# Performance work log

Measured on AMD Instinct MI355X. Metric: run time of the kernel, lower is better.

Reference implementation:

```python
import jax, jax.numpy as jnp
from jax import lax
import numpy as np

D_MODEL = 1024
BATCH = 8
SEQ = 4096
DEPTH = 2

HEAD_DIM = 64
ROPE_THETA = 500000.0
PARTIAL_ROT = HEAD_DIM // 4
NORM_EPS = 1e-6
Q_BLOCK = 128

NSA_HEADS = 8
NSA_GROUPS = 2
NSA_REP = NSA_HEADS // NSA_GROUPS
CMP_LEN = 32
CMP_STRIDE = 16
CMP_HID = 4 * HEAD_DIM
SLC_LEN = 64
SLC_TOPK = 16
WIN = 512
NSA_Q_BLOCK = 32

FOX_HEADS = 8

MLA_HEADS = 8
MLA_Q_LORA = 384
MLA_KV_LORA = 256
MLA_NOPE = 64
MLA_ROPE = 32
MLA_V = 64

D_FF = 2816
CONV_W = 3

NSA_W = NSA_HEADS * HEAD_DIM
NSA_KV_W = NSA_GROUPS * HEAD_DIM
FOX_W = FOX_HEADS * HEAD_DIM
MLA_W = MLA_HEADS * MLA_V

IN_SIZES = (
    NSA_W,
    6 * NSA_KV_W,
    3 * NSA_HEADS,
    3 * FOX_W,
    FOX_HEADS,
    MLA_Q_LORA,
    MLA_KV_LORA,
    MLA_ROPE,
    3 * D_MODEL,
)
N_IN = NSA_W + 6 * NSA_KV_W + 3 * NSA_HEADS + 3 * FOX_W + FOX_HEADS + MLA_Q_LORA + MLA_KV_LORA + MLA_ROPE + 3 * D_MODEL


def rms_norm(x, g):
    xf = x.astype(jnp.float32)
    y = xf * lax.rsqrt(jnp.mean(xf * xf, axis=-1, keepdims=True) + NORM_EPS)
    return (y * g.astype(jnp.float32)).astype(x.dtype)


def rotary(x, positions, rot_dim):
    half = rot_dim // 2
    inv_freq = ROPE_THETA ** (-jnp.arange(half, dtype=jnp.float32) / half)
    ang = positions.astype(jnp.float32)[..., None] * inv_freq
    ang = ang.reshape(ang.shape[:2] + (1,) * (x.ndim - 3) + (half,))
    cos, sin = jnp.cos(ang), jnp.sin(ang)
    xr = x[..., :rot_dim].astype(jnp.float32)
    x1, x2 = xr[..., :half], xr[..., half:]
    rot = jnp.concatenate([x1 * cos - x2 * sin, x2 * cos + x1 * sin], axis=-1).astype(x.dtype)
    return jnp.concatenate([rot, x[..., rot_dim:]], axis=-1)


def masked_softmax(s, mask):
    s = jnp.where(mask, s.astype(jnp.float32), -jnp.inf)
    m = jnp.max(s, axis=-1, keepdims=True)
    m = jnp.where(jnp.isfinite(m), m, 0.0)
    p = jnp.exp(s - m)
    return p / jnp.maximum(jnp.sum(p, axis=-1, keepdims=True), 1e-30)


def causal_attention_blocked(q, k, v, scale, log_decay=None):
    B, S, H, _ = q.shape
    dv = v.shape[-1]
    k_pos = jnp.arange(S)
    F = None if log_decay is None else jnp.transpose(log_decay, (0, 2, 1))

    def block(i):
        t0 = i * Q_BLOCK
        qb = lax.dynamic_slice_in_dim(q, t0, Q_BLOCK, axis=1)
        s = jnp.einsum('bqhd,bshd->bhqs', qb, k).astype(jnp.float32) * scale
        if F is not None:
            fq = lax.dynamic_slice_in_dim(F, t0, Q_BLOCK, axis=2)
            s = s + fq[..., None] - F[:, :, None, :]
        q_pos = t0 + jnp.arange(Q_BLOCK)
        p = masked_softmax(s, k_pos[None, :] <= q_pos[:, None])
        return jnp.einsum('bhqs,bshd->bqhd', p.astype(v.dtype), v)

    out = lax.map(block, jnp.arange(S // Q_BLOCK))
    return jnp.moveaxis(out, 0, 1).reshape(B, S, H, dv)


def nsa_mixer(q, kv, gate_logits, positions, pe_k, w1_k, w2_k, pe_v, w1_v, w2_v):
    B, S, _ = q.shape
    G, R, Dh = NSA_GROUPS, NSA_REP, HEAD_DIM
    scale = Dh ** -0.5
    q = q.reshape(B, S, G, R, Dh)
    k_cmp, v_cmp, k_slc, v_slc, k_win, v_win = [t.reshape(B, S, G, Dh) for t in jnp.split(kv, 6, axis=-1)]

    n_cmp = (S - CMP_LEN) // CMP_STRIDE + 1
    blk_idx = CMP_STRIDE * np.arange(n_cmp)[:, None] + np.arange(CMP_LEN)[None, :]

    def compress(t, pe, w1, w2):
        blocks = t[:, blk_idx] + pe[:, None, :]
        blocks = jnp.transpose(blocks, (0, 1, 3, 2, 4)).reshape(B, n_cmp, G, CMP_LEN * Dh)
        return jax.nn.gelu(blocks @ w1) @ w2

    kc = compress(k_cmp, pe_k, w1_k, w2_k)
    vc = compress(v_cmp, pe_v, w1_v, w2_v)
    t_np = np.arange(S)
    cmp_end = CMP_STRIDE * np.arange(n_cmp) + CMP_LEN - 1
    s_cmp = jnp.einsum('bsgrd,bngd->bgrsn', q, kc).astype(jnp.float32) * scale
    p_cmp = masked_softmax(s_cmp, cmp_end[None, :] <= t_np[:, None])
    o_cmp = jnp.einsum('bgrsn,bngd->bsgrd', p_cmp.astype(vc.dtype), vc)

    n_slc = S // SLC_LEN
    c0 = CMP_STRIDE * np.arange(n_cmp)[:, None]
    s0 = SLC_LEN * np.arange(n_slc)[None, :]
    overlap = np.clip(np.minimum(c0 + CMP_LEN, s0 + SLC_LEN) - np.maximum(c0, s0), 0, None) / CMP_LEN
    imp = jnp.einsum('bgrsn,nj->bgsj', p_cmp, jnp.asarray(overlap, jnp.float32))
    cur = t_np // SLC_LEN
    j = np.arange(n_slc)
    forced = (j[None, :] == 0) | (j[None, :] == cur[:, None]) | (j[None, :] == cur[:, None] - 1)
    future = j[None, :] > cur[:, None]
    imp = jnp.where(forced, 1e9, jnp.where(future, -1e9, imp))
    n_top = min(SLC_TOPK, n_slc)
    _, sel = lax.top_k(imp, n_top)

    q_r = rotary(q, positions, PARTIAL_ROT)
    k_slc = rotary(k_slc, positions, PARTIAL_ROT)
    k_win = rotary(k_win, positions, PARTIAL_ROT)
    k_slc_b = jnp.transpose(k_slc.reshape(B, n_slc, SLC_LEN, G, Dh), (0, 3, 1, 2, 4))
    v_slc_b = jnp.transpose(v_slc.reshape(B, n_slc, SLC_LEN, G, Dh), (0, 3, 1, 2, 4))
    pad = ((0, 0), (WIN, 0), (0, 0), (0, 0))
    k_win_p = jnp.pad(k_win, pad)
    v_win_p = jnp.pad(v_win, pad)
    b_ix = jnp.arange(B)[:, None, None, None]
    g_ix = jnp.arange(G)[None, :, None, None]
    QB = NSA_Q_BLOCK

    def block(i):
        t0 = i * QB
        qb = lax.dynamic_slice_in_dim(q_r, t0, QB, axis=1)
        tq = t0 + jnp.arange(QB)
        idx = lax.dynamic_slice_in_dim(sel, t0, QB, axis=2)
        kg = k_slc_b[b_ix, g_ix, idx]
        vg = v_slc_b[b_ix, g_ix, idx]
        s = jnp.einsum('bqgrd,bgqnld->bgrqnl', qb, kg).astype(jnp.float32) * scale
        s_pos = idx[..., None] * SLC_LEN + jnp.arange(SLC_LEN)
        m_sel = (s_pos <= tq[None, None, :, None, None]).reshape(B, G, 1, QB, n_top * SLC_LEN)
        p = masked_softmax(s.reshape(B, G, R, QB, n_top * SLC_LEN), m_sel)
        o_s = jnp.einsum('bgrqk,bgqkd->bqgrd', p.astype(vg.dtype), vg.reshape(B, G, QB, n_top * SLC_LEN, Dh))
        kw = lax.dynamic_slice_in_dim(k_win_p, t0, QB + WIN, axis=1)
        vw = lax.dynamic_slice_in_dim(v_win_p, t0, QB + WIN, axis=1)
        s_w = jnp.einsum('bqgrd,bkgd->bgrqk', qb, kw).astype(jnp.float32) * scale
        kpos = t0 - WIN + jnp.arange(QB + WIN)
        diff = tq[:, None] - kpos[None, :]
        m_win = (kpos[None, :] >= 0) & (diff >= 0) & (diff < WIN)
        p_w = masked_softmax(s_w, m_win)
        o_w = jnp.einsum('bgrqk,bkgd->bqgrd', p_w.astype(vw.dtype), vw)
        return o_s, o_w

    o_slc, o_win = lax.map(block, jnp.arange(S // QB))
    o_slc = jnp.moveaxis(o_slc, 0, 1).reshape(B, S, G, R, Dh)
    o_win = jnp.moveaxis(o_win, 0, 1).reshape(B, S, G, R, Dh)
    g = jax.nn.sigmoid(gate_logits.astype(jnp.float32)).astype(q.dtype).reshape(B, S, G, R, 3)
    o = g[..., 0:1] * o_cmp + g[..., 1:2] * o_slc + g[..., 2:3] * o_win
    return o.reshape(B, S, NSA_W)


def fox_mixer(qkv, f_logits, b_forget):
    B, S, _ = qkv.shape
    q, k, v = [t.reshape(B, S, FOX_HEADS, HEAD_DIM) for t in jnp.split(qkv, 3, axis=-1)]
    log_f = jax.nn.log_sigmoid(f_logits.astype(jnp.float32) + b_forget.astype(jnp.float32))
    F = jnp.cumsum(log_f, axis=1)
    o = causal_attention_blocked(q, k, v, HEAD_DIM ** -0.5, F)
    return o.reshape(B, S, FOX_W)


def mla_mixer(c_q, c_kv, k_rope, positions, q_norm, w_uq, kv_norm, w_ukv):
    B, S, _ = c_q.shape
    H = MLA_HEADS
    q = (rms_norm(c_q, q_norm) @ w_uq).reshape(B, S, H, MLA_NOPE + MLA_ROPE)
    kv = (rms_norm(c_kv, kv_norm) @ w_ukv).reshape(B, S, H, MLA_NOPE + MLA_V)
    q_nope, q_pe = q[..., :MLA_NOPE], rotary(q[..., MLA_NOPE:], positions, MLA_ROPE)
    k_nope, v = kv[..., :MLA_NOPE], kv[..., MLA_NOPE:]
    k_pe = rotary(k_rope, positions, MLA_ROPE)
    qf = jnp.concatenate([q_nope, q_pe], axis=-1)
    kf = jnp.concatenate([k_nope, jnp.broadcast_to(k_pe[:, :, None, :], (B, S, H, MLA_ROPE))], axis=-1)
    o = causal_attention_blocked(qf, kf, v, (MLA_NOPE + MLA_ROPE) ** -0.5)
    return o.reshape(B, S, MLA_W)


def hybrid_mixer(x, positions, norm, w_in, b_forget, pe_k, w1_k, w2_k, pe_v, w1_v, w2_v,
                 q_norm, w_uq, kv_norm, w_ukv, w_br_nsa, w_br_fox, w_br_mla, w_out):
    B, S, D = x.shape
    h = rms_norm(x, norm)
    proj = h @ w_in
    (nsa_q, nsa_kv, nsa_g, fox_qkv, fox_f, mla_cq, mla_ckv, mla_kr, merge_g) = jnp.split(
        proj, np.cumsum(IN_SIZES)[:-1].tolist(), axis=-1)
    o_nsa = nsa_mixer(nsa_q, nsa_kv, nsa_g, positions, pe_k, w1_k, w2_k, pe_v, w1_v, w2_v)
    o_fox = fox_mixer(fox_qkv, fox_f, b_forget)
    o_mla = mla_mixer(mla_cq, mla_ckv, mla_kr, positions, q_norm, w_uq, kv_norm, w_ukv)
    gates = jax.nn.sigmoid(merge_g.astype(jnp.float32)).astype(x.dtype).reshape(B, S, 3, D)
    merged = (gates[:, :, 0] * (o_nsa @ w_br_nsa)
              + gates[:, :, 1] * (o_fox @ w_br_fox)
              + gates[:, :, 2] * (o_mla @ w_br_mla))
    return merged @ w_out


def conv_ffn(x, norm, w_up, conv_w, conv_b, w_down):
    S = x.shape[1]
    h = rms_norm(x, norm)
    u, v = jnp.split(h @ w_up, 2, axis=-1)
    up = jnp.pad(u, ((0, 0), (CONV_W - 1, 0), (0, 0)))
    uc = sum(conv_w[k] * up[:, k:k + S] for k in range(CONV_W)) + conv_b
    return (jax.nn.silu(uc) * v) @ w_down


def setup_inputs(seed: int = 0) -> dict:
    key = jax.random.key(seed)
    ks = jax.random.split(key, 32)
    f32 = jnp.float32
    L = DEPTH

    def nrm(i, shape, scale):
        return jax.random.normal(ks[i], shape, f32) * scale

    x = nrm(0, (BATCH, SEQ, D_MODEL), 1.0)
    positions = (jax.random.randint(ks[1], (BATCH, 1), 0, 1024, dtype=jnp.int32)
                 + jnp.arange(SEQ, dtype=jnp.int32)[None, :])
    return {
        "x": x,
        "positions": positions,
        "mix_norm": 1.0 + nrm(2, (L, D_MODEL), 0.02),
        "w_in": nrm(3, (L, D_MODEL, N_IN), D_MODEL ** -0.5),
        "b_forget": jax.random.uniform(ks[4], (L, FOX_HEADS), f32, 2.0, 6.0),
        "cmp_pe_k": nrm(5, (L, CMP_LEN, HEAD_DIM), 0.1),
# ... rest of the reference not shown
```

## Files before the change

### kernel.hip

```cpp
#include <hip/hip_runtime.h>
#include <hip/hip_cooperative_groups.h>
#include <stdint.h>
#include <stdio.h>
#include <type_traits>
namespace cg = cooperative_groups;

#ifndef ONE_LAUNCH
#define ONE_LAUNCH 1

#endif

#define DI __device__ __forceinline__
typedef unsigned short bf16_t;
typedef short bf16x8 __attribute__((ext_vector_type(8)));
typedef float f32x4 __attribute__((ext_vector_type(4)));
typedef float f32x16 __attribute__((ext_vector_type(16)));
typedef float f32x2 __attribute__((ext_vector_type(2)));
typedef __bf16 bfx2 __attribute__((ext_vector_type(2)));
typedef unsigned u32x4 __attribute__((ext_vector_type(4)));
typedef unsigned u32x2 __attribute__((ext_vector_type(2)));
typedef unsigned long long u64;

constexpr int T_ = 32768, S_ = 4096, NB_ = 8, D_ = 1024, DFF_ = 2816, NIN_ = 6592;
constexpr float EPS_ = 1e-6f;
// ... 568 lines not shown
    for (int s = 0; s < nsub; ++s) { const f32x4 a = score(s); mx = fmaxf(mx, fmaxf(fmaxf(a[0], a[1]), fmaxf(a[2], a[3]))); }
    mx = fmaxf(mx, __shfl_xor(mx, 16)); mx = fmaxf(mx, __shfl_xor(mx, 32));
    if (mx == -INFINITY) mx = 0.f;
    float sum = 0.f;
#pragma unroll 1
    for (int s = 0; s < nsub; ++s) { const f32x4 a = score(s); sum += (ex2(a[0] - mx) + ex2(a[1] - mx)) + (ex2(a[2] - mx) + ex2(a[3] - mx)); }
    sum += __shfl_xor(sum, 16); sum += __shfl_xor(sum, 32);
    const float inv = 1.f / fmaxf(sum, 1e-30f);
    f32x4 oacc[4];
#pragma unroll
    for (int j = 0; j < 4; ++j) oacc[j] = (f32x4){0.f, 0.f, 0.f, 0.f};
#pragma unroll
    for (int c = 0; c < 8; ++c) {
      asm volatile("" ::: "memory");
      if (2 * c < nsub) {
        f32x4 pa = score(2 * c), pb = {-INFINITY, -INFINITY, -INFINITY, -INFINITY};
        if (2 * c + 1 < nsub) pb = score(2 * c + 1);
#pragma unroll
        for (int r = 0; r < 4; ++r) { pa[r] = ex2(pa[r] - mx) * inv; pb[r] = ex2(pb[r] - mx) * inv; }
        impa[2 * c] += pa[0] + pa[1] + pa[2] + 0.5f * pa[3]; p3a[2 * c] += pa[3];
        impa[2 * c + 1] += pb[0] + pb[1] + pb[2] + 0.5f * pb[3]; p3a[2 * c + 1] += pb[3];
        const u32x4 pw = {pk2(pa[0], pa[1]), pk2(pa[2], pa[3]), pk2(pb[0], pb[1]), pk2(pb[2], pb[3])};
        const bf16x8 pf = __builtin_bit_cast(bf16x8, pw);
#pragma unroll
        for (int j = 0; j < 4; ++j) {
          const bf16_t* vr = vcs + (j * 16 + l15) * VC_LD + c * 32 + quad * 4;
          const u32x2 lo = *(const u32x2*)vr, hi = *(const u32x2*)(vr + 16);
          const u32x4 vw = {lo[0], lo[1], hi[0], hi[1]};
          oacc[j] = mfma16(__builtin_bit_cast(bf16x8, vw), pf, oacc[j]);
        }
      }
    }
    const float g0 = gts[head * 3 + 0];
    bf16_t* op = (bf16_t*)(p.ws + O_ONSA) + trow * 512 + head * 64 + quad * 4;
#pragma unroll
    for (int j = 0; j < 4; ++j) store4(op + j * 16, oacc[j], g0);
  }
  __syncthreads();
  float* myimp = imps + wid * 1024 + l15 * 64;
  const int cur = tq >> 6;
#pragma unroll
  for (int s = 0; s < 16; ++s) {
    const float up = __shfl(p3a[s], (lane + 48) & 63);
    const float up0 = s ? __shfl(p3a[s ? s - 1 : 0], (lane + 48) & 63) : 0.f;
    const float prev = quad ? up : up0;
    float v = impa[s] + 0.5f * prev;
    const int j = 4 * s + quad;
    if (j == 0 || j == cur || j == cur - 1) v = 1e9f; else if (j > cur) v = -1e9f;
    myimp[j] = v;
  }
  __syncthreads();
  u64* sel = (u64*)(p.ws + O_SEL) + (size_t)(b * 2 + g) * S_ + t0 + wid * 16;
#pragma unroll 1
  for (int q = 0; q < 16; ++q) {
    const float mine = imps[wid * 1024 + q * 64 + lane]; int rank = 0;
#pragma unroll
    for (int i = 0; i < 64; ++i) { const float v = __uint_as_float(__builtin_amdgcn_readlane(__float_as_uint(mine), i)); rank += (v > mine || (v == mine && i < lane)) ? 1 : 0; }
    const u64 m = __ballot(rank < 16);
    if (lane == 0) sel[q] = m;
  }
  __syncthreads();
}
constexpr int PC_ITEMS = NB_ * 2 * 32;
DI void phase_c(const Params& p, unsigned char* smem) { for (int it = blockIdx.x; it < PC_ITEMS; it += gridDim.x) cmp_item(p, it, smem); }

enum { M_FOX = 0, M_MLA = 1, M_WIN = 2, M_SLC = 3 };
template <int MODE> struct ACfg { static constexpr int DQK = MODE == M_MLA ? 96 : 64, KLD = DQK + 8, NKC = DQK / 8 * 64, KCH = (NKC + NTHR - 1) / NTHR, K_ELEMS = 64 * KLD, V_ELEMS = 64 * 72, STAGE = K_ELEMS + V_ELEMS + 128; };
struct AState { f32x16 o[2]; f32x16 mr; float m, l; };

template <int MODE>
DI void flash_pass(AState& st, const bf16x8* qf, u64 tmask, u64 wmask,
                   const bf16_t* kbase, size_t kld, const bf16_t* kpe, const bf16_t* vtbase, const float* fbias,
                   int tq, u64 mysel, bf16_t* smem) {
  typedef ACfg<MODE> C;
  const int tid = TIDX(), lane = tid & 63, l31 = lane & 31, half = lane >> 5;
  u32x4 rk[C::KCH], rv; float rf = 0.f;
  auto gload = [&](int j) {
    const int k0 = j * 64;
#pragma unroll
    for (int i = 0; i < C::KCH; ++i) {
      const int c = tid + NTHR * i;
      if (c < C::NKC) {
        if constexpr (MODE == M_MLA) { const int key = c / 12, dc = c % 12; rk[i] = dc < 8 ? *(const u32x4*)(kbase + (size_t)(k0 + key) * kld + dc * 8) : *(const u32x4*)(kpe + (size_t)(k0 + key) * 32 + (dc - 8) * 8); }
        else { const int key = c >> 3, dc = c & 7; rk[i] = *(const u32x4*)(kbase + (size_t)(k0 + key) * kld + dc * 8); }
      }
    }
    { const int d = tid >> 3, kc = tid & 7; rv = *(const u32x4*)(vtbase + (size_t)d * S_ + k0 + kc * 8); }
    if constexpr (MODE == M_FOX) { if (tid < 64) rf = fbias[k0 + tid]; }
  };
  auto sstore = [&](int buf) {
    bf16_t* Ks = smem + buf * C::STAGE; bf16_t* Vs = Ks + C::K_ELEMS;
#pragma unroll
    for (int i = 0; i < C::KCH; ++i) {
      const int c = tid + NTHR * i;
      if (c < C::NKC) {
        if constexpr (MODE == M_MLA) { const int key = c / 12, dc = c % 12; *(u32x4*)(Ks + key * C::KLD + dc * 8) = rk[i]; }
        else { const int key = c >> 3, dc = c & 7; *(u32x4*)(Ks + key * C::KLD + dc * 8) = rk[i]; }
      }
    }
    {
      const int d = tid >> 3, kc = tid & 7, cgp = kc >> 1, a = kc & 1;
      bf16_t* dst = Vs + d * 72 + cgp * 16 + 4 * a;
      *(u32x2*)dst = (u32x2){rv[0], rv[1]}; *(u32x2*)(dst + 8) = (u32x2){rv[2], rv[3]};
    }
    if constexpr (MODE == M_FOX) { if (tid < 64) ((float*)(Vs + C::V_ELEMS))[tid] = rf; }
  };
  u64 tm = tmask;
  if (tm == 0) return;
  int j = __builtin_ctzll(tm); tm &= tm - 1;
  gload(j); sstore(0); __syncthreads();
  int buf = 0;
  const int tmin = __builtin_amdgcn_readfirstlane(tq - l31), tmax = tmin + 31;
  while (true) {
    const int jn = tm ? __builtin_ctzll(tm) : -1; if (tm) tm &= tm - 1;
    if (jn >= 0) gload(jn);
    bool active = (wmask >> j) & 1;
    if constexpr (MODE == M_SLC) active = active && __any((mysel >> j) & 1);
    if (active) {
      const bf16_t* Ks = smem + buf * C::STAGE; const bf16_t* Vs = Ks + C::K_ELEMS;
      f32x16 s0 = st.mr, s1 = st.mr;
      const bf16_t* kr = Ks + l31 * C::KLD + half * 8;
#pragma unroll
      for (int ks = 0; ks < C::DQK / 16; ++ks) {
        s0 = mfma32(*(const bf16x8*)(kr + ks * 16), qf[ks], s0);
        s1 = mfma32(*(const bf16x8*)(kr + 32 * C::KLD + ks * 16), qf[ks], s1);
      }
      const int k0 = j * 64;
      if constexpr (MODE == M_FOX) {
        const float* fb = (const float*)(Vs + C::V_ELEMS) + 4 * half;
#pragma unroll
        for (int g4 = 0; g4 < 4; ++g4) {
          const f32x4 b0 = *(const f32x4*)(fb + 8 * g4), b1 = *(const f32x4*)(fb + 32 + 8 * g4);
#pragma unroll
          for (int r = 0; r < 4; ++r) { s0[4 * g4 + r] += b0[r]; s1[4 * g4 + r] += b1[r]; }
        }
      }
      bool need = k0 + 63 > tmin;
      if constexpr (MODE == M_WIN) need = need || (k0 <= tmax - 512);
      if constexpr (MODE == M_SLC) {
        if (!need) {
          const bool rsel = ((mysel >> j) & 1) != 0;
          if (!__all(rsel)) {
#pragma unroll
            for (int r = 0; r < 16; ++r) { s0[r] = rsel ? s0[r] : -INFINITY; s1[r] = rsel ? s1[r] : -INFINITY; }
          }
        }
      }
      if (need) {
        const bool rowok = MODE == M_SLC ? ((mysel >> j) & 1) != 0 : true;
#pragma unroll
        for (int r = 0; r < 16; ++r) {
          const int key = k0 + (r & 3) + 8 * (r >> 2) + 4 * half;
          bool ok0 = rowok && key <= tq, ok1 = rowok && key + 32 <= tq;
          if constexpr (MODE == M_WIN) { ok0 = ok0 && (tq - key < 512); ok1 = ok1 && (tq - key - 32 < 512); }
          s0[r] = ok0 ? s0[r] : -INFINITY; s1[r] = ok1 ? s1[r] : -INFINITY;
        }
      }
      int im = (int)0x80000000;
#pragma unroll
      for (int r = 0; r < 16; ++r) im = max(im, max(__float_as_int(s0[r]), __float_as_int(s1[r])));
      im = max(im, __shfl_xor(im, 32));
      constexpr int TBITS = 0x41200000;
      if (__any(im > TBITS)) {
        const float d = im > TBITS ? __int_as_float(im) : 0.f;
        const float a = ex2(-d);
#pragma unroll
        for (int r = 0; r < 16; ++r) { s0[r] -= d; s1[r] -= d; st.o[0][r] *= a; st.o[1][r] *= a; }
        st.l *= a; st.m += d;
#pragma unroll
        for (int r = 0; r < 16; ++r) st.mr[r] = -st.m;
      }
      float sum = 0.f;
#pragma unroll
      for (int r = 0; r < 16; ++r) { s0[r] = ex2(s0[r]); s1[r] = ex2(s1[r]); sum += s0[r] + s1[r]; }
      st.l += sum;
      const bf16_t* vr = Vs + l31 * 72 + half * 8;
#pragma unroll
      for (int c = 0; c < 4; ++c) {
        u32x4 pw;
        if (c < 2) pw = (u32x4){pk2(s0[8 * c + 0], s0[8 * c + 1]), pk2(s0[8 * c + 2], s0[8 * c + 3]), pk2(s0[8 * c + 4], s0[8 * c + 5]), pk2(s0[8 * c + 6], s0[8 * c + 7])};
        else pw = (u32x4){pk2(s1[8 * (c - 2) + 0], s1[8 * (c - 2) + 1]), pk2(s1[8 * (c - 2) + 2], s1[8 * (c - 2) + 3]), pk2(s1[8 * (c - 2) + 4], s1[8 * (c - 2) + 5]), pk2(s1[8 * (c - 2) + 6], s1[8 * (c - 2) + 7])};
        const bf16x8 pf = __builtin_bit_cast(bf16x8, pw);
        st.o[0] = mfma32(*(const bf16x8*)(vr + c * 16), pf, st.o[0]);
        st.o[1] = mfma32(*(const bf16x8*)(vr + 32 * 72 + c * 16), pf, st.o[1]);
      }
    }
    if (jn >= 0) sstore(buf ^ 1);
    __syncthreads();
    if (jn < 0) break;
    j = jn; buf ^= 1;
  }
}
DI void astate_init(AState& s) {
#pragma unroll
  for (int r = 0; r < 16; ++r) { s.o[0][r] = 0.f; s.o[1][r] = 0.f; }
#pragma unroll
  for (int r = 0; r < 16; ++r) s.mr[r] = 0.f;
  s.m = 0.f; s.l = 0.f;
}
DI u64 lowbits(int n) { return n >= 64 ? ~0ull : ((1ull << n) - 1ull); }

template <int MODE> DI void dense_attn_item(const Params& p, int b, int h, int qt, bf16_t* smem) {
  const int lane = TIDX() & 63, wid = TIDX() >> 6, l31 = lane & 31, half = lane >> 5;
  const int t0 = qt * 256, tq = t0 + wid * 32 + l31; const size_t trow = (size_t)b * S_ + tq;
  constexpr int NQ = ACfg<MODE>::DQK / 16;
  bf16x8 qf[NQ];
  const bf16_t* qp = MODE == M_FOX ? (const bf16_t*)(p.ws + O_FOXQ) + trow * 512 + h * 64 : (const bf16_t*)(p.ws + O_MLAQ) + trow * 768 + h * 96;
#pragma unroll
  for (int ks = 0; ks < NQ; ++ks) qf[ks] = *(const bf16x8*)(qp + ks * 16 + half * 8);
  AState st; astate_init(st);
  const u64 tmask = lowbits(4 * qt + 4), wmask = lowbits(((t0 + wid * 32 + 31) >> 6) + 1);
  if constexpr (MODE == M_FOX)
    flash_pass<M_FOX>(st, qf, tmask, wmask, (const bf16_t*)(p.ws + O_FOXK) + (size_t)b * S_ * 512 + h * 64, 512, nullptr,
                      (const bf16_t*)(p.ws + O_FOXVT) + (size_t)(b * 8 + h) * 64 * S_, (const float*)(p.ws + O_F2) + (size_t)(b * 8 + h) * S_, tq, 0ull, smem);
  else
    flash_pass<M_MLA>(st, qf, tmask, wmask, (const bf16_t*)(p.ws + O_MLAKN) + (size_t)b * S_ * 512 + h * 64, 512, (const bf16_t*)(p.ws + O_MLAKPE) + (size_t)b * S_ * 32,
                      (const bf16_t*)(p.ws + O_MLAVT) + (size_t)(b * 8 + h) * 64 * S_, nullptr, tq, 0ull, smem);
  const float l = st.l + __shfl_xor(st.l, 32), inv = 1.f / fmaxf(l, 1e-30f);
  bf16_t* op = (bf16_t*)qp;
#pragma unroll
  for (int dt = 0; dt < 2; ++dt)
#pragma unroll
    for (int g4 = 0; g4 < 4; ++g4) {
      const int d = dt * 32 + g4 * 8 + half * 4;
      *(u32x2*)(op + d) = (u32x2){pk2(st.o[dt][4 * g4] * inv, st.o[dt][4 * g4 + 1] * inv), pk2(st.o[dt][4 * g4 + 2] * inv, st.o[dt][4 * g4 + 3] * inv)};
    }
}
DI void nsa_attn_item(const Params& p, int b, int g, int qt, bf16_t* smem) {
  const int lane = TIDX() & 63, wid = TIDX() >> 6, l31 = lane & 31, half = lane >> 5;
  const int t0 = qt * 64, tw0 = t0 + (wid >> 2) * 32, tq = tw0 + l31, head = g * 4 + (wid & 3); const size_t trow = (size_t)b * S_ + tq;
  bf16x8 qf[4];
  const bf16_t* qp = (const bf16_t*)(p.ws + O_NSAQ) + trow * 512 + head * 64;
#pragma unroll
  for (int ks = 0; ks < 4; ++ks) qf[ks] = *(const bf16x8*)(qp + ks * 16 + half * 8);
  {
    const float* rp = (const float*)(p.ws + O_ROPE8) + trow * 16;
    u32x4 me = __builtin_bit_cast(u32x4, qf[0]), ot;
#pragma unroll
    for (int e = 0; e < 4; ++e) ot[e] = __shfl_xor(me[e], 32);
    unsigned res[4];
#pragma unroll
    for (int e = 0; e < 4; ++e) {
      float o2[2];
#pragma unroll
      for (int u = 0; u < 2; ++u) {
        const int f = 2 * e + u; const float cs = rp[2 * f], sn = rp[2 * f + 1];
        const float a = bf2f((bf16_t)(u ? me[e] >> 16 : me[e] & 0xffffu)), o = bf2f((bf16_t)(u ? ot[e] >> 16 : ot[e] & 0xffffu));
        o2[u] = half == 0 ? a * cs - o * sn : a * cs + o * sn;
      }
      res[e] = pk2(o2[0], o2[1]);
    }
    qf[0] = __builtin_bit_cast(bf16x8, (u32x4){res[0], res[1], res[2], res[3]});
  }
  const float* gts = (const float*)(p.ws + O_GATES) + trow * 24 + head * 3;
  const int cur = t0 >> 6;
  f32x16 res[2];
  {
    AState st; astate_init(st);
    const int first = t0 >= 511 ? (t0 - 511) >> 6 : 0, firstw = tw0 >= 511 ? (tw0 - 511) >> 6 : 0;
    const u64 tmask = lowbits(cur + 1) & ~lowbits(first), wmask = lowbits(cur + 1) & ~lowbits(firstw);
    flash_pass<M_WIN>(st, qf, tmask, wmask, (const bf16_t*)(p.ws + O_KWIN) + (size_t)b * S_ * 128 + g * 64, 128, nullptr,
                      (const bf16_t*)(p.ws + O_VWINT) + (size_t)(b * 2 + g) * 64 * S_, nullptr, tq, 0ull, smem);
    const float l = st.l + __shfl_xor(st.l, 32), sc = gts[2] / fmaxf(l, 1e-30f);
#pragma unroll
    for (int r = 0; r < 16; ++r) { res[0][r] = st.o[0][r] * sc; res[1][r] = st.o[1][r] * sc; }
  }
  {
    AState st; astate_init(st);
    const u64* selp = (const u64*)(p.ws + O_SEL) + (size_t)(b * 2 + g) * S_;
    const u64 mysel = selp[tq];
    const u64 m64 = selp[t0 + lane];
    unsigned lo = (unsigned)m64, hi = (unsigned)(m64 >> 32);
#pragma unroll
    for (int o = 32; o >= 1; o >>= 1) { lo |= __shfl_xor(lo, o); hi |= __shfl_xor(hi, o); }
    const u64 um = (((u64)(unsigned)__builtin_amdgcn_readfirstlane(hi) << 32) | (u64)(unsigned)__builtin_amdgcn_readfirstlane(lo)) & lowbits(cur + 1);
    flash_pass<M_SLC>(st, qf, um, um, (const bf16_t*)(p.ws + O_KSLC) + (size_t)b * S_ * 128 + g * 64, 128, nullptr,
                      (const bf16_t*)(p.ws + O_VSLCT) + (size_t)(b * 2 + g) * 64 * S_, nullptr, tq, mysel, smem);
    const float l = st.l + __shfl_xor(st.l, 32), sc = gts[1] / fmaxf(l, 1e-30f);
#pragma unroll
    for (int r = 0; r < 16; ++r) { res[0][r] += st.o[0][r] * sc; res[1][r] += st.o[1][r] * sc; }
  }
  bf16_t* op = (bf16_t*)(p.ws + O_ONSA) + trow * 512 + head * 64;
#pragma unroll
  for (int dt = 0; dt < 2; ++dt)
#pragma unroll
    for (int g4 = 0; g4 < 4; ++g4) {
      const int d = dt * 32 + g4 * 8 + half * 4;
      const u32x2 oc = *(const u32x2*)(op + d);
      const float c0 = bf2f((bf16_t)(oc[0] & 0xffffu)), c1 = bf2f((bf16_t)(oc[0] >> 16)), c2 = bf2f((bf16_t)(oc[1] & 0xffffu)), c3 = bf2f((bf16_t)(oc[1] >> 16));
      *(u32x2*)(op + d) = (u32x2){pk2(res[dt][4 * g4] + c0, res[dt][4 * g4 + 1] + c1), pk2(res[dt][4 * g4 + 2] + c2, res[dt][4 * g4 + 3] + c3)};
    }
}
constexpr int PD_ITEMS = 16 * 192;
DI void phase_d(const Params& p, unsigned char* smem) {
  for (int it = blockIdx.x; it < PD_ITEMS; it += gridDim.x) {
    const int r = it / 192, w = it % 192, qt = 15 - r;
    if (w < 64) dense_attn_item<M_MLA>(p, w >> 3, w & 7, qt, (bf16_t*)smem);
    else if (w < 128) dense_attn_item<M_FOX>(p, (w - 64) >> 3, (w - 64) & 7, qt, (bf16_t*)smem);
    else { const int i = w - 128, bg = i & 15, q4 = i >> 4; nsa_attn_item(p, bg >> 1, bg & 1, qt * 4 + q4, (bf16_t*)smem); }
  }
}

DI void merge_tile(const Params& p, int layer, int tm, int tn, bf16_t* smem) {
  const bf16_t* wl = (const bf16_t*)(p.ws + O_W) + (size_t)layer * W_LAYER;
  const int lane = TIDX() & 63, wid = TIDX() >> 6, wm = wid >> 2, wn = wid & 3, l15 = lane & 15, quad = lane >> 4;
  f32x4 mg[4][2]; zero_acc<4, 2>(mg);
  unsigned* gsp = (unsigned*)((unsigned char*)smem + 2 * GemmLds<4, 2>::STAGE * 2) + TIDX();
#pragma unroll 1
  for (int br = 0; br < 3; ++br) {
    {
      f32x4 ga[4][2]; zero_acc<4, 2>(ga);
      RowPtr ap{(const bf16_t*)(p.ws + O_XG) + (size_t)tm * 128 * D_, (size_t)D_}, bp{wl + W_G + ((size_t)br * 1024 + tn * 128) * D_, (size_t)D_};
      gemm_main<4, 2, true>(ga, ap, 64, bp, 64, 16, smem);
#pragma unroll
      for (int i = 0; i < 4; ++i) {
        const float rs = rstd_from16((const float*)(p.ws + O_SSQ) + (size_t)(tm * 128 + wm * 64 + i * 16 + l15) * 16, 1.f / 1024.f);
#pragma unroll
        for (int j = 0; j < 2; ++j) {
          gsp[((i * 2 + j) * 2 + 0) * NTHR] = pk2(sigmoidf_(ga[i][j][0] * rs), sigmoidf_(ga[i][j][1] * rs));
          gsp[((i * 2 + j) * 2 + 1) * NTHR] = pk2(sigmoidf_(ga[i][j][2] * rs), sigmoidf_(ga[i][j][3] * rs));
        }
      }
    }
    f32x4 ba[4][2]; zero_acc<4, 2>(ba);
    RowPtr bp2{wl + (br == 0 ? W_BN : br == 1 ? W_BF : W_BM) + (size_t)tn * 128 * 512, (size_t)512};
    const bf16_t* abase = (const bf16_t*)(p.ws + (br == 0 ? O_ONSA : br == 1 ? O_FOXQ : O_MLAQ));
    const int ald = br == 2 ? 768 : 512;
    RowPtr ap2{abase + (size_t)tm * 128 * ald, (size_t)ald};
    gemm_main<4, 2, true>(ba, ap2, br == 2 ? 96 : 64, bp2, 64, 8, smem);
#pragma unroll
    for (int i = 0; i < 4; ++i)
#pragma unroll
      for (int j = 0; j < 2; ++j) {
        const unsigned w0 = gsp[((i * 2 + j) * 2 + 0) * NTHR], w1 = gsp[((i * 2 + j) * 2 + 1) * NTHR];
        mg[i][j][0] += bf2f((bf16_t)(w0 & 0xffffu)) * ba[i][j][0];
        mg[i][j][1] += bf2f((bf16_t)(w0 >> 16)) * ba[i][j][1];
        mg[i][j][2] += bf2f((bf16_t)(w1 & 0xffffu)) * ba[i][j][2];
        mg[i][j][3] += bf2f((bf16_t)(w1 >> 16)) * ba[i][j][3];
      }
  }
  bf16_t* stg = (bf16_t*)((unsigned char*)smem + 106496 + wid * 5120);
#pragma unroll
  for (int i = 0; i < 4; ++i)
#pragma unroll
    for (int j = 0; j < 2; ++j) *(u32x2*)(stg + (i * 16 + l15) * 40 + j * 16 + quad * 4) = (u32x2){pk2(mg[i][j][0], mg[i][j][1]), pk2(mg[i][j][2], mg[i][j][3])};
  stage_out<64, 32, 40>(stg, (bf16_t*)(p.ws + O_MERGED) + (size_t)(tm * 128 + wm * 64) * D_ + tn * 128 + wn * 32, (size_t)D_, lane);
}
DI void phase_e(const Params& p, int layer, unsigned char* smem) {
  xcd_tiles(32, 8, [&](int tm, int tn) { merge_tile(p, layer, tm, tn, (bf16_t*)smem); });
}

DI void resid_tile(const Params& p, const bf16_t* A, int K, const bf16_t* W, const float* xold, const float* gnext, int tm, int tn, bf16_t* smem) {
  f32x4 acc[8][4]; zero_acc<8, 4>(acc);
  RowPtr ap{A + (size_t)tm * 256 * K, (size_t)K}, bp{W + (size_t)tn * 256 * K, (size_t)K};
  gemm_main<8, 4, true>(acc, ap, 64, bp, 64, K / 64, smem);
  const int lane = TIDX() & 63, wid = TIDX() >> 6, wm = wid >> 2, wn = wid & 3, l15 = lane & 15, quad = lane >> 4;
  bf16_t* stg = smem + wid * STG_WAVE;
#pragma unroll
  for (int i = 0; i < 8; ++i) {
    const int t = tm * 256 + wm * 128 + i * 16 + l15, c0 = tn * 256 + wn * 64 + quad * 4; float s = 0.f;
#pragma unroll
    for (int j = 0; j < 4; ++j) {
      const size_t off = (size_t)t * D_ + c0 + j * 16;
      const f32x4 xn = *(const f32x4*)(xold + off) + acc[i][j];
      *(f32x4*)(p.out + off) = xn;
      s += xn[0] * xn[0] + xn[1] * xn[1] + xn[2] * xn[2] + xn[3] * xn[3];
      if (gnext) { const f32x4 gv = *(const f32x4*)(gnext + c0 + j * 16); *(u32x2*)(stg + (i * 16 + l15) * STG_LD + j * 16 + quad * 4) = (u32x2){pk2(xn[0] * gv[0], xn[1] * gv[1]), pk2(xn[2] * gv[2], xn[3] * gv[3])}; }
    }
    s += __shfl_xor(s, 16); s += __shfl_xor(s, 32);
    if (quad == 0) ((float*)(p.ws + O_SSQ))[(size_t)t * 16 + tn * 4 + wn] = s;
  }
  if (gnext) stage_out<128, 64, STG_LD>(stg, (bf16_t*)(p.ws + O_XG) + (size_t)(tm * 256 + wm * 128) * D_ + tn * 256 + wn * 64, (size_t)D_, lane);
  __syncthreads();
}
DI void phase_f(const Params& p, int layer, unsigned char* smem) {
  const bf16_t* wl = (const bf16_t*)(p.ws + O_W) + (size_t)layer * W_LAYER;
  xcd_tiles(16, 4, [&](int tm, int tn) { resid_tile(p, (const bf16_t*)(p.ws + O_MERGED), 1024, wl + W_OUT, layer == 0 ? p.x : p.out, p.ffn_norm + layer * D_, tm, tn, (bf16_t*)smem); });
}
DI void phase_h(const Params& p, int layer, unsigned char* smem) {
  const bf16_t* wl = (const bf16_t*)(p.ws + O_W) + (size_t)layer * W_LAYER;
  xcd_tiles(16, 4, [&](int tm, int tn) { resid_tile(p, (const bf16_t*)(p.ws + O_ACT), DFF_, wl + W_DN, p.out, layer == 0 ? p.mix_norm + D_ : nullptr, tm, tn, (bf16_t*)smem); });
}

struct UpRowPtr { const bf16_t* base; int s0;
  DI unsigned operator()(int r) const { const int s = s0 + r; return (unsigned)((s < 0 || s >= S_) ? 0 : s) * (unsigned)D_; }
  DI bool ok(int r) const { const int s = s0 + r; return s >= 0 && s < S_; } };
constexpr int PG_MT = 17;
DI void ffnup_tile(const Params& p, int layer, int b, int mt, int tn, bf16_t* smem) {
  const bf16_t* wl = (const bf16_t*)(p.ws + O_W) + (size_t)layer * W_LAYER;
  f32x4 acc[8][4]; zero_acc<8, 4>(acc);
  const int s0 = 254 * mt - 2;
  UpRowPtr ap{(const bf16_t*)(p.ws + O_XG) + (size_t)b * S_ * D_, s0}; RowPtr bp{wl + W_UP + (size_t)tn * 256 * D_, (size_t)D_};
  gemm_main<8, 4, true>(acc, ap, 64, bp, 64, 16, smem);
  const int tid = TIDX(), lane = tid & 63, wid = tid >> 6, wm = wid >> 2, wn = wid & 3, l15 = lane & 15, quad = lane >> 4;
  constexpr int LDU = 136; bf16_t* U = smem; bf16_t* V = smem + 256 * LDU;
  {
    bf16_t* dstb = (wn < 2 ? U : V) + (wn & 1) * 64 + quad * 4;
#pragma unroll
    for (int i = 0; i < 8; ++i) {
      const int row = wm * 128 + i * 16 + l15, s = s0 + row;
      const float rs = (s >= 0 && s < S_) ? rstd_from16((const float*)(p.ws + O_SSQ) + ((size_t)b * S_ + s) * 16, 1.f / 1024.f) : 0.f;
#pragma unroll
      for (int j = 0; j < 4; ++j) store4(dstb + row * LDU + j * 16, acc[i][j], rs);
    }
  }
  __syncthreads();
  {
    const int cc = tid & 15, cg0 = tn * 128 + cc * 8;
    const float* cw = p.conv_w + (size_t)layer * 3 * DFF_ + cg0; const float* cbp = p.conv_b + (size_t)layer * DFF_ + cg0;
    float w0[8], w1[8], w2[8], cb[8];
#pragma unroll
    for (int e = 0; e < 8; ++e) { w0[e] = cw[e]; w1[e] = cw[DFF_ + e]; w2[e] = cw[2 * DFF_ + e]; cb[e] = cbp[e]; }
    bf16_t* act = (bf16_t*)(p.ws + O_ACT);
#pragma unroll 2
    for (int it = 0; it < 8; ++it) {
      const int row = it * 32 + (tid >> 4), s = s0 + row;
      if (row >= 2 && s < S_) {
        const u32x4 u0 = *(const u32x4*)(U + (row - 2) * LDU + cc * 8), u1 = *(const u32x4*)(U + (row - 1) * LDU + cc * 8), u2 = *(const u32x4*)(U + row * LDU + cc * 8), vv = *(const u32x4*)(V + row * LDU + cc * 8);
        unsigned o[4];
#pragma unroll
        for (int e = 0; e < 4; ++e) {
          float r2[2];
#pragma unroll
          for (int h = 0; h < 2; ++h) {
            const int k = 2 * e + h;
            const float a0 = bf2f((bf16_t)(h ? u0[e] >> 16 : u0[e] & 0xffffu)), a1 = bf2f((bf16_t)(h ? u1[e] >> 16 : u1[e] & 0xffffu)), a2 = bf2f((bf16_t)(h ? u2[e] >> 16 : u2[e] & 0xffffu)), vx = bf2f((bf16_t)(h ? vv[e] >> 16 : vv[e] & 0xffffu));
            const float uc = w0[k] * a0 + w1[k] * a1 + w2[k] * a2 + cb[k];
            r2[h] = uc * sigmoidf_(uc) * vx;
          }
          o[e] = pk2(r2[0], r2[1]);
        }
        __builtin_nontemporal_store((u32x4){o[0], o[1], o[2], o[3]}, (u32x4*)(act + ((size_t)b * S_ + s) * DFF_ + cg0));
      }
    }
  }
  __syncthreads();
}
DI void phase_g(const Params& p, int layer, unsigned char* smem) {
  xcd_tiles(PG_MT, 22, [&](int tmg, int tn) { ffnup_tile(p, layer, tmg / PG_MT, tmg % PG_MT, tn, (bf16_t*)smem); });
}

DI void phase_final(const Params& p) {
  const int lane = TIDX() & 63, wid = TIDX() >> 6;
  for (int it = blockIdx.x; it < T_ / 8; it += gridDim.x) {
    const int t = it * 8 + wid; const float rs = rstd_from16((const float*)(p.ws + O_SSQ) + (size_t)t * 16, 1.f / 1024.f);
    float* xr = p.out + (size_t)t * D_;
#pragma unroll
    for (int c = 0; c < 4; ++c) { const int k = c * 256 + lane * 4; const f32x4 v = *(const f32x4*)(xr + k), gv = *(const f32x4*)(p.final_norm + k); *(f32x4*)(xr + k) = v * rs * gv; }
  }
}

#define XB_TMO      128
#define XB_XCNT(j)  (256  + 64 * (j))
#define XB_XSUB(j)  (1280 + 64 * (j))
#define XB_XGEN(j)  (2304 + 64 * (j))
#define XB_TOP      3328
#define XB_TOPGEN   3392
#define XCD_BAR_WORDS 3456
#define XB_SPIN_CAP (1u << 22)
#define LAS __attribute__((address_space(3)))
DI unsigned xb_ld(unsigned* p)              { return __hip_atomic_load(p, __ATOMIC_RELAXED, __HIP_MEMORY_SCOPE_AGENT); }
DI unsigned xb_add(unsigned* p, unsigned v) { return __hip_atomic_fetch_add(p, v, __ATOMIC_RELAXED, __HIP_MEMORY_SCOPE_AGENT); }
DI unsigned xb_xcc_id() { return (unsigned)__builtin_amdgcn_s_getreg((3 << 11) | 20) & 0xFu; }
#define XB_SPIN(cond, bar) do { unsigned _sp = 0; while (cond) { __builtin_amdgcn_s_sleep(1); \
    if ((++_sp & 255u) == 0u) { if (xb_ld(&(bar)[XB_TMO])) break; if (_sp > XB_SPIN_CAP) { atomicAdd(&(bar)[XB_TMO], 1u); break; } } } } while (0)
struct XcdBarrier { unsigned* bar; unsigned x; volatile LAS unsigned* st; };
DI XcdBarrier xcd_barrier_post(unsigned* bar, volatile LAS unsigned* st) {
  XcdBarrier b; b.bar = bar; b.x = xb_xcc_id(); b.st = st;
  if (threadIdx.x == 0) (void)xb_add(&bar[XB_XCNT(b.x)], 1u);
  return b;
}
DI void xcd_barrier_complete(unsigned* bar, unsigned x, unsigned& nloc, unsigned& nx) {
  const unsigned G = gridDim.x * gridDim.y * gridDim.z;
  unsigned sum, cnt, mine, sp = 0u;
  for (;;) {
    sum = 0u; cnt = 0u; mine = 0u;
#pragma unroll
    for (unsigned j = 0; j < 16; ++j) { const unsigned c = xb_ld(&bar[XB_XCNT(j)]); sum += c; cnt += (c > 0u) ? 1u : 0u; mine = (j == x) ? c : mine; }
    if (sum == G) break;
    __builtin_amdgcn_s_sleep(1);
    if ((++sp & 255u) == 0u) { if (xb_ld(&bar[XB_TMO])) break; if (sp > XB_SPIN_CAP) { atomicAdd(&bar[XB_TMO], 1u); break; } }
  }
  nloc = mine > 0u ? mine : 1u; nx = cnt > 0u ? cnt : 1u;
}
DI void xcd_barrier(const XcdBarrier& b) {
  asm volatile("s_waitcnt vmcnt(0)" ::: "memory");
  __syncthreads();
  if (threadIdx.x == 0) {
    unsigned* bar = b.bar;
    __builtin_amdgcn_s_waitcnt(0);
    unsigned nloc = b.st[0], nx = b.st[1];
    if (nloc == 0u) { xcd_barrier_complete(bar, b.x, nloc, nx); b.st[0] = nloc; b.st[1] = nx; }
    const unsigned old = xb_add(&bar[XB_XSUB(b.x)], 1u);
    const unsigned gen = old / nloc;
    if (old + 1u == (gen + 1u) * nloc) {
      __builtin_amdgcn_fence(__ATOMIC_RELEASE, "agent");
      asm volatile("s_waitcnt vmcnt(0)" ::: "memory");
      const unsigned og = xb_add(&bar[XB_TOP], 1u);
      const unsigned tg = og / nx;
      if (og + 1u == (tg + 1u) * nx) xb_add(&bar[XB_TOPGEN], 1u);
      else XB_SPIN(xb_ld(&bar[XB_TOPGEN]) == tg, bar);
      __builtin_amdgcn_fence(__ATOMIC_ACQUIRE, "agent");
      xb_add(&bar[XB_XGEN(b.x)], 1u);
      asm volatile("s_waitcnt vmcnt(0)" ::: "memory");
    } else {
      XB_SPIN(xb_ld(&bar[XB_XGEN(b.x)]) == gen, bar);
      __builtin_amdgcn_fence(__ATOMIC_ACQUIRE, "agent");
      asm volatile("s_waitcnt vmcnt(0)" ::: "memory");
    }
  }
  __syncthreads();
}
DI void run_phase(const Params& p, int ph, unsigned char* smem) {
  if (ph == 0) { phase_prep(p, smem); return; }
  if (ph == 17) { phase_final(p); return; }
  const int layer = (ph - 1) >> 3, s = (ph - 1) & 7;
#ifdef PROBE_DUP
  if ((PROBE_DUP >> s) & 1) {
    switch (s) { case 0: phase_inproj(p, layer, smem); break; case 1: phase_b(p, layer, smem); break; case 2: phase_c(p, smem); break; case 4: phase_e(p, layer, smem); break; case 6: phase_g(p, layer, smem); break; default: break; }
    __syncthreads();
  }
#endif
  switch (s) {
    case 0: phase_inproj(p, layer, smem); break;
    case 1: phase_b(p, layer, smem); break;
    case 2: phase_c(p, smem); break;
    case 3: phase_d(p, smem); break;
    case 4: phase_e(p, layer, smem); break;
    case 5: phase_f(p, layer, smem); break;
    case 6: phase_g(p, layer, smem); break;
    default: phase_h(p, layer, smem); break;
  }
}
constexpr int N_PHASES = 18;

#if ONE_LAUNCH
template <int PH> DI void run_all(const Params& p, unsigned char* smem, cg::grid_group& grid, const XcdBarrier& xb) {
  run_phase(p, PH, smem);
  if constexpr (PH + 1 < N_PHASES) {
    if constexpr (PH == 0) grid.sync(); else xcd_barrier(xb);
    run_all<PH + 1>(p, smem, grid, xb);
  }
}
__global__ void __launch_bounds__(NTHR, 2) mega_kernel(Params p) {
  __shared__ __attribute__((aligned(16))) unsigned char smem[SMEM_BYTES];
  __shared__ uint4 xb_words;
  if (threadIdx.x == 0) xb_words = make_uint4(0u, 0u, 0u, 0u);
  __syncthreads();
  const XcdBarrier xb = xcd_barrier_post((unsigned*)(p.ws + O_BAR), (volatile LAS unsigned*)&xb_words);
  cg::grid_group grid = cg::this_grid();
  run_all<0>(p, smem, grid, xb);
}
#else
template <int PH> __global__ void __launch_bounds__(NTHR, 2) phase_kernel(Params p) {
  __shared__ __attribute__((aligned(16))) unsigned char smem[SMEM_BYTES];
  run_phase(p, PH, smem);
}
template <int PH> static void launch_phases(const Params& p, hipStream_t stream) {
  hipLaunchKernelGGL((phase_kernel<PH>), dim3(256), dim3(NTHR), 0, stream, p);
  if constexpr (PH + 1 < N_PHASES) launch_phases<PH + 1>(p, stream);
}
#endif

extern "C" void kernel_launch(void* const* d_in, const int* in_sizes, int n_in, void* d_out, int out_size, void* d_ws, size_t ws_size, hipStream_t stream) {
  if (ws_size < O_END || n_in < 25) { fprintf(stderr, "workspace too small: %zu < %zu\n", ws_size, (size_t)O_END); return; }
  Params p{};
  p.x = (const float*)d_in[0]; p.pos = (const int*)d_in[1]; p.mix_norm = (const float*)d_in[2]; p.w_in = (const float*)d_in[3]; p.b_forget = (const float*)d_in[4];
  p.pe_k = (const float*)d_in[5]; p.w1_k = (const float*)d_in[6]; p.w2_k = (const float*)d_in[7]; p.pe_v = (const float*)d_in[8]; p.w1_v = (const float*)d_in[9]; p.w2_v = (const float*)d_in[10];
  p.q_norm = (const float*)d_in[11]; p.w_uq = (const float*)d_in[12]; p.kv_norm = (const float*)d_in[13]; p.w_ukv = (const float*)d_in[14];
  p.wbr_nsa = (const float*)d_in[15]; p.wbr_fox = (const float*)d_in[16]; p.wbr_mla = (const float*)d_in[17]; p.w_out = (const float*)d_in[18];
  p.ffn_norm = (const float*)d_in[19]; p.w_up = (const float*)d_in[20]; p.conv_w = (const float*)d_in[21]; p.conv_b = (const float*)d_in[22]; p.w_down = (const float*)d_in[23]; p.final_norm = (const float*)d_in[24];
  p.out = (float*)d_out; p.ws = (unsigned char*)d_ws;
#if ONE_LAUNCH
  static int grid_blocks = 0;
  if (!grid_blocks) {
    int dev = 0, cus = 0, per_cu = 0;
    hipGetDevice(&dev); hipDeviceGetAttribute(&cus, hipDeviceAttributeMultiprocessorCount, dev);
    hipOccupancyMaxActiveBlocksPerMultiprocessor(&per_cu, mega_kernel, NTHR, 0);
    if (per_cu > 1) per_cu = 1;
    grid_blocks = cus * per_cu;
  }
  hipMemsetAsync(p.ws + O_BAR, 0, XCD_BAR_WORDS * 4, stream);
  void* args[] = {&p};
  hipError_t e = hipLaunchCooperativeKernel((void*)mega_kernel, dim3(grid_blocks), dim3(NTHR), args, 0, stream);
  if (e != hipSuccess) fprintf(stderr, "cooperative launch failed: %s (grid %d)\n", hipGetErrorString(e), grid_blocks);
#else
  launch_phases<0>(p, stream);
#endif
}
```

Before: 6.391 ms.

## Fuse merge-tile GEMM segments into one continuous double-buffered pipeline

The merge tile used to run six separate GEMM calls (gate GEMM and branch GEMM for each of three branches), each with its own prologue and epilogue. These become a single software-pipelined K loop across all six segments. The global loads for the next segment are prefetched while the current segment's last tile is computed, so the pipeline does not drain at segment boundaries. In exchange, the loop carries more register state and has custom indexing that must handle the segments' differing strides and K lengths correctly.

```diff
diff --git a/kernel.hip b/kernel.hip
--- a/kernel.hip
+++ b/kernel.hip
@@ -894,42 +894,92 @@
 }
 
 DI void merge_tile(const Params& p, int layer, int tm, int tn, bf16_t* smem) {
+  typedef GemmLds<4, 2> L;
   const bf16_t* wl = (const bf16_t*)(p.ws + O_W) + (size_t)layer * W_LAYER;
-  const int lane = TIDX() & 63, wid = TIDX() >> 6, wm = wid >> 2, wn = wid & 3, l15 = lane & 15, quad = lane >> 4;
+  const int tid = TIDX(), lane = tid & 63, wid = tid >> 6, wm = wid >> 2, wn = wid & 3, l15 = lane & 15, quad = lane >> 4;
   f32x4 mg[4][2]; zero_acc<4, 2>(mg);
-  unsigned* gsp = (unsigned*)((unsigned char*)smem + 2 * GemmLds<4, 2>::STAGE * 2) + TIDX();
+  f32x4 acc[4][2]; zero_acc<4, 2>(acc);
+  unsigned* gsp = (unsigned*)((unsigned char*)smem + 2 * L::STAGE * 2) + tid;
+  const bf16_t* la; const bf16_t* lb; unsigned lald, lbld; int laks, lnk;
+  auto get_seg = [&](int sg) {
+    const int br = sg >> 1;
+    if ((sg & 1) == 0) { la = (const bf16_t*)(p.ws + O_XG) + (size_t)tm * 128 * D_; lald = D_; laks = 64; lb = wl + W_G + ((size_t)br * 1024 + tn * 128) * D_; lbld = D_; lnk = 16; }
+    else {
+      lald = br == 2 ? 768u : 512u; laks = br == 2 ? 96 : 64; lnk = 8; lbld = 512u;
+      la = (const bf16_t*)(p.ws + (br == 0 ? O_ONSA : br == 1 ? O_FOXQ : O_MLAQ)) + (size_t)tm * 128 * lald;
+      lb = wl + (br == 0 ? W_BN : br == 1 ? W_BF : W_BM) + (size_t)tn * 128 * 512;
+    }
+  };
+  unsigned pa[2], pb[2]; u32x4 ra[2], rb[2];
+  auto set_offsets = [&]() {
+#pragma unroll
+    for (int i = 0; i < 2; ++i) { const int c = tid + NTHR * i; pa[i] = (unsigned)(c >> 3) * lald + (c & 7) * 8; pb[i] = (unsigned)(c >> 3) * lbld + (c & 7) * 8; }
+  };
+  int ls = 0, lkt = 0;
+  get_seg(0); set_offsets();
+  auto gload_next = [&]() {
+    const bf16_t* ab = la + (size_t)lkt * laks; const bf16_t* bb = lb + (size_t)lkt * 64;
+#pragma unroll
+    for (int i = 0; i < 2; ++i) { ra[i] = *(const u32x4*)(ab + pa[i]); rb[i] = *(const u32x4*)(bb + pb[i]); }
+    if (++lkt == lnk) {
+      if (ls + 1 < 6) { ++ls; lkt = 0; get_seg(ls); set_offsets(); } else lkt = lnk - 1;
+    }
+  };
+  auto sstore = [&](int buf) {
+    bf16_t* As = smem + buf * L::STAGE; bf16_t* Bs = As + L::A_ELEMS;
+#pragma unroll
+    for (int i = 0; i < 2; ++i) { const int c = tid + NTHR * i; *(u32x4*)(As + (c >> 3) * LDT + (c & 7) * 8) = ra[i]; *(u32x4*)(Bs + (c >> 3) * LDT + (c & 7) * 8) = rb[i]; }
+  };
+  gload_next(); sstore(0); __syncthreads();
+  int buf = 0;
 #pragma unroll 1
-  for (int br = 0; br < 3; ++br) {
-    {
-      f32x4 ga[4][2]; zero_acc<4, 2>(ga);
-      RowPtr ap{(const bf16_t*)(p.ws + O_XG) + (size_t)tm * 128 * D_, (size_t)D_}, bp{wl + W_G + ((size_t)br * 1024 + tn * 128) * D_, (size_t)D_};
-      gemm_main<4, 2, true>(ga, ap, 64, bp, 64, 16, smem);
+  for (int sg = 0; sg < 6; ++sg) {
+    const int nk = (sg & 1) ? 8 : 16;
+#pragma unroll 1
+    for (int kt = 0; kt < nk; ++kt) {
+      gload_next();
+      __builtin_amdgcn_sched_barrier(0);
+      const bf16_t* As = smem + buf * L::STAGE + (wm * 64 + l15) * LDT + quad * 8;
+      const bf16_t* Bs = smem + buf * L::STAGE + L::A_ELEMS + (wn * 32 + l15) * LDT + quad * 8;
+#pragma unroll
+      for (int ks = 0; ks < 2; ++ks) {
+        bf16x8 b[2];
+#pragma unroll
+        for (int j = 0; j < 2; ++j) b[j] = *(const bf16x8*)(Bs + j * 16 * LDT + ks * 32);
+#pragma unroll
+        for (int i = 0; i < 4; ++i) {
+          const bf16x8 a = *(const bf16x8*)(As + i * 16 * LDT + ks * 32);
+#pragma unroll
+          for (int j = 0; j < 2; ++j) acc[i][j] = mfma16(b[j], a, acc[i][j]);
+        }
+      }
+      sstore(buf ^ 1);
+      __syncthreads();
+      buf ^= 1;
+    }
+    if ((sg & 1) == 0) {
 #pragma unroll
       for (int i = 0; i < 4; ++i) {
         const float rs = rstd_from16((const float*)(p.ws + O_SSQ) + (size_t)(tm * 128 + wm * 64 + i * 16 + l15) * 16, 1.f / 1024.f);
 #pragma unroll
         for (int j = 0; j < 2; ++j) {
-          gsp[((i * 2 + j) * 2 + 0) * NTHR] = pk2(sigmoidf_(ga[i][j][0] * rs), sigmoidf_(ga[i][j][1] * rs));
-          gsp[((i * 2 + j) * 2 + 1) * NTHR] = pk2(sigmoidf_(ga[i][j][2] * rs), sigmoidf_(ga[i][j][3] * rs));
+          gsp[((i * 2 + j) * 2 + 0) * NTHR] = pk2(sigmoidf_(acc[i][j][0] * rs), sigmoidf_(acc[i][j][1] * rs));
+          gsp[((i * 2 + j) * 2 + 1) * NTHR] = pk2(sigmoidf_(acc[i][j][2] * rs), sigmoidf_(acc[i][j][3] * rs));
         }
       }
-    }
-    f32x4 ba[4][2]; zero_acc<4, 2>(ba);
-    RowPtr bp2{wl + (br == 0 ? W_BN : br == 1 ? W_BF : W_BM) + (size_t)tn * 128 * 512, (size_t)512};
-    const bf16_t* abase = (const bf16_t*)(p.ws + (br == 0 ? O_ONSA : br == 1 ? O_FOXQ : O_MLAQ));
-    const int ald = br == 2 ? 768 : 512;
-    RowPtr ap2{abase + (size_t)tm * 128 * ald, (size_t)ald};
-    gemm_main<4, 2, true>(ba, ap2, br == 2 ? 96 : 64, bp2, 64, 8, smem);
-#pragma unroll
-    for (int i = 0; i < 4; ++i)
-#pragma unroll
-      for (int j = 0; j < 2; ++j) {
-        const unsigned w0 = gsp[((i * 2 + j) * 2 + 0) * NTHR], w1 = gsp[((i * 2 + j) * 2 + 1) * NTHR];
-        mg[i][j][0] += bf2f((bf16_t)(w0 & 0xffffu)) * ba[i][j][0];
-        mg[i][j][1] += bf2f((bf16_t)(w0 >> 16)) * ba[i][j][1];
-        mg[i][j][2] += bf2f((bf16_t)(w1 & 0xffffu)) * ba[i][j][2];
-        mg[i][j][3] += bf2f((bf16_t)(w1 >> 16)) * ba[i][j][3];
-      }
+    } else {
+#pragma unroll
+      for (int i = 0; i < 4; ++i)
+#pragma unroll
+        for (int j = 0; j < 2; ++j) {
+          const unsigned w0 = gsp[((i * 2 + j) * 2 + 0) * NTHR], w1 = gsp[((i * 2 + j) * 2 + 1) * NTHR];
+          mg[i][j][0] += bf2f((bf16_t)(w0 & 0xffffu)) * acc[i][j][0];
+          mg[i][j][1] += bf2f((bf16_t)(w0 >> 16)) * acc[i][j][1];
+          mg[i][j][2] += bf2f((bf16_t)(w1 & 0xffffu)) * acc[i][j][2];
+          mg[i][j][3] += bf2f((bf16_t)(w1 >> 16)) * acc[i][j][3];
+        }
+    }
+    zero_acc<4, 2>(acc);
   }
   bf16_t* stg = (bf16_t*)((unsigned char*)smem + 106496 + wid * 5120);
 #pragma unroll
```

Measured after the change: 6.374 ms. No clear change (-0.3%).
